# Kernel optimization log

Measured on AMD Instinct MI355X. Metric: run time of the kernel, lower is better.

The kernel has to match this reference:

```python
import math
import jax, jax.numpy as jnp
from jax import lax
import numpy as np

D_MODEL = 1024
BATCH = 2
SEQ = 8192
DEPTH = 4
DEC_BATCH = 128
DEC_SEQ = 8
PAST_LEN = 8192

N_EVEN = (DEPTH + 1) // 2
N_ODD = DEPTH // 2

ML_HEADS = 4
ML_DK = 128
ML_DV = 128
ML_WIDTH = ML_HEADS * ML_DV
ML_CHUNK = 64

SC_WIDTH = D_MODEL // 2
CONV_W = 3

ATT_HEADS = 16
KV_HEADS = 4
HEAD_DIM = 64
GROUP = ATT_HEADS // KV_HEADS
WINDOW = 128
WIN_BUF = min(WINDOW, PAST_LEN)
ROPE_THETA = 10000.0

D_FF = 2816

EPS = 1e-6
IN_A = 4 * ML_WIDTH + 2 * ML_HEADS + 3 * SC_WIDTH
QKV_W = (ATT_HEADS + 2 * KV_HEADS) * HEAD_DIM


def rms_norm(x, g):
    xf = x.astype(jnp.float32)
    y = xf * lax.rsqrt(jnp.mean(xf * xf, axis=-1, keepdims=True) + EPS)
    return (y * g.astype(jnp.float32)).astype(x.dtype)


def rope(x, pos):
    half = HEAD_DIM // 2
    inv = ROPE_THETA ** (-jnp.arange(half, dtype=jnp.float32) / half)
    ang = pos.astype(jnp.float32)[:, None] * inv[None, :]
    cos = jnp.cos(ang)[:, None, :]
    sin = jnp.sin(ang)[:, None, :]
    xf = x.astype(jnp.float32)
    x1, x2 = xf[..., :half], xf[..., half:]
    return jnp.concatenate([x1 * cos - x2 * sin, x2 * cos + x1 * sin], axis=-1).astype(x.dtype)


def causal_conv(u, prev, w):
    S = u.shape[1]
    up = jnp.concatenate([prev.astype(u.dtype), u], axis=1)
    y = up[:, 0:S] * w[0]
    for j in range(1, CONV_W):
        y = y + up[:, j:j + S] * w[j]
    return y, up[:, S:]


def mlstm_chunk_step(carry, inp):
    C, n, m = carry
    q, k, v, ig, lf = inp
    L = q.shape[-2]
    causal = jnp.tril(jnp.ones((L, L), dtype=bool))
    b = jnp.cumsum(lf, axis=-1)
    dlog = jnp.where(causal, b[..., :, None] - b[..., None, :] + ig[..., None, :], -jnp.inf)
    g = b + m[..., None]
    m_t = jnp.maximum(jnp.max(dlog, axis=-1), g)
    w = jnp.exp(dlog - m_t[..., None])
    wg = jnp.exp(g - m_t)
    s = jnp.einsum('bhtd,bhsd->bhts', q, k) * w
    num = wg[..., None] * jnp.einsum('bhtd,bhde->bhte', q, C) + jnp.einsum('bhts,bhse->bhte', s, v)
    den = wg * jnp.einsum('bhtd,bhd->bht', q, n) + jnp.sum(s, axis=-1)
    h = num / jnp.maximum(jnp.abs(den), jnp.exp(-m_t))[..., None]
    bL = b[..., -1]
    a = bL[..., None] - b + ig
    m_new = jnp.maximum(bL + m, jnp.max(a, axis=-1))
    wc = jnp.exp(bL + m - m_new)
    ws = jnp.exp(a - m_new[..., None])
    C_new = wc[..., None, None] * C + jnp.einsum('bhs,bhsd,bhse->bhde', ws, k, v)
    n_new = wc[..., None] * n + jnp.einsum('bhs,bhsd->bhd', ws, k)
    return (C_new, n_new, m_new), h


def mlstm(q, k, v, ig, lf, C0, n0, m0):
    B, H, S, _ = q.shape
    L = math.gcd(S, ML_CHUNK)
    NC = S // L

    def chunks(a):
        return jnp.moveaxis(a.reshape((B, H, NC, L) + a.shape[3:]), 2, 0)

    (C, n, m), h = lax.scan(mlstm_chunk_step, (C0, n0, m0),
                            (chunks(q), chunks(k), chunks(v), chunks(ig), chunks(lf)))
    h = jnp.moveaxis(h, 0, 2).reshape(B, H, S, h.shape[-1])
    return h, C, n, m


def mixer_ab(h, C0, n0, m0, sc_prev, w_in, b_if, out_norm, conv_w, w_out):
    B, S, _ = h.shape
    f32 = jnp.float32
    z = h @ w_in
    splits = [int(i) for i in np.cumsum([ML_WIDTH] * 4 + [2 * ML_HEADS] + [SC_WIDTH] * 2)]
    zq, zk, zv, zo, zg, zb, zc, zx = jnp.split(z, splits, axis=-1)

    def heads(a):
        return a.reshape(B, S, ML_HEADS, -1).transpose(0, 2, 1, 3).astype(f32)

    gates = (zg.astype(f32) + b_if.astype(f32)).transpose(0, 2, 1)
    ig = gates[:, :ML_HEADS]
    lf = jax.nn.log_sigmoid(gates[:, ML_HEADS:])
    hm, C, n, m = mlstm(heads(zq), heads(zk) * (ML_DK ** -0.5), heads(zv), ig, lf,
                        C0.astype(f32), n0.astype(f32), m0.astype(f32))
    hm = rms_norm(hm.transpose(0, 2, 1, 3).astype(h.dtype), out_norm.reshape(ML_HEADS, ML_DV))
    hm = (hm * jax.nn.sigmoid(zo).reshape(B, S, ML_HEADS, ML_DV)).reshape(B, S, ML_WIDTH)
    u, sc_new = causal_conv(zc * zx, sc_prev, conv_w)
    y = jnp.concatenate([hm, zb * u], axis=-1) @ w_out
    return y, C, n, m, sc_new


def qkv_heads(h, w_qkv, q_norm, k_norm, pos):
    B, S, _ = h.shape
    z = h @ w_qkv
    q, k, v = jnp.split(z, [ATT_HEADS * HEAD_DIM, (ATT_HEADS + KV_HEADS) * HEAD_DIM], axis=-1)
    q = rope(rms_norm(q.reshape(B, S, ATT_HEADS, HEAD_DIM), q_norm), pos)
    k = rope(rms_norm(k.reshape(B, S, KV_HEADS, HEAD_DIM), k_norm), pos)
    v = v.reshape(B, S, KV_HEADS, HEAD_DIM)
    return q, k, v


def sink_attention(q, k, v, mask, sink):
    s = jnp.einsum('...tkgd,...skd->...kgts', q, k).astype(jnp.float32) * (HEAD_DIM ** -0.5)
    s = jnp.where(mask, s, -jnp.inf)
    sk = jnp.broadcast_to(sink.astype(jnp.float32).reshape(KV_HEADS, GROUP, 1, 1), s.shape[:-1] + (1,))
    p = jax.nn.softmax(jnp.concatenate([s, sk], axis=-1), axis=-1)[..., :-1]
    return jnp.einsum('...kgts,...skd->...tkgd', p.astype(v.dtype), v)


def attn_prompt(h, w_qkv, q_norm, k_norm, sink, w_out):
    B, S, _ = h.shape
    pos = jnp.arange(S, dtype=jnp.int32)
    q, k, v = qkv_heads(h, w_qkv, q_norm, k_norm, pos)
    NB = S // WINDOW
    qb = q.reshape(B, NB, WINDOW, KV_HEADS, GROUP, HEAD_DIM)

    def with_prev(a):
        ab = a.reshape(B, NB, WINDOW, KV_HEADS, HEAD_DIM)
        prev = jnp.concatenate([jnp.zeros_like(ab[:, :1]), ab[:, :-1]], axis=1)
        return jnp.concatenate([prev, ab], axis=2)

    blk = jnp.arange(NB)[:, None, None]
    qpos = blk * WINDOW + jnp.arange(WINDOW)[None, :, None]
    kpos = (blk - 1) * WINDOW + jnp.arange(2 * WINDOW)[None, None, :]
    d = qpos - kpos
    mask = (d >= 0) & (d < WINDOW) & (kpos >= 0)
    o = sink_attention(qb, with_prev(k), with_prev(v), mask[:, None, None], sink)
    y = o.reshape(B, S, ATT_HEADS * HEAD_DIM) @ w_out
    return y, k[:, S - WIN_BUF:], v[:, S - WIN_BUF:]


def attn_sample(h, buf_k, buf_v, w_qkv, q_norm, k_norm, sink, w_out):
    B, L, _ = h.shape
    WB = buf_k.shape[1]
    pos = PAST_LEN + jnp.arange(L, dtype=jnp.int32)
    q, k, v = qkv_heads(h, w_qkv, q_norm, k_norm, pos)
    kk = jnp.concatenate([buf_k.astype(k.dtype), k], axis=1)
    vv = jnp.concatenate([buf_v.astype(v.dtype), v], axis=1)
    kpos = PAST_LEN - WB + jnp.arange(WB + L, dtype=jnp.int32)
    d = pos[:, None] - kpos[None, :]
    mask = (d >= 0) & (d < WINDOW)
    o = sink_attention(q.reshape(B, L, KV_HEADS, GROUP, HEAD_DIM), kk, vv, mask, sink)
    y = o.reshape(B, L, ATT_HEADS * HEAD_DIM) @ w_out
    return y, kk[:, L:], vv[:, L:]


def conv_ffn(h, prev, w_up, conv_w, w_down):
    u = h @ w_up
    u, new_prev = causal_conv(u, prev, conv_w)
    g, a = jnp.split(u, 2, axis=-1)
    return (jax.nn.silu(g) * a) @ w_down, new_prev


def run_trunk(x, c, prompt, st_C, st_n, st_m, st_sc, st_wk, st_wv, st_ffn,
              norm1, norm2, w_ada, b_ada, a_w_in, a_b_if, a_out_norm, a_conv_w, a_w_out,
              c_w_qkv, c_q_norm, c_k_norm, c_sink, c_w_out, f_w_up, f_conv_w, f_w_down):
    Cs, ns, ms, scs, wks, wvs, ffs = [], [], [], [], [], [], []
    for l in range(DEPTH):
        mod = jax.nn.silu(c) @ w_ada[l] + b_ada[l]
        sh1, sc1, g1, sh2, sc2, g2 = jnp.split(mod[:, None, :], 6, axis=-1)
        h = rms_norm(x, norm1[l]) * (1 + sc1) + sh1
        if l % 2 == 0:
            i = l // 2
            y, C, n, m, sc_new = mixer_ab(h, st_C[i], st_n[i], st_m[i], st_sc[i], a_w_in[i], a_b_if[i],
                                          a_out_norm[i], a_conv_w[i], a_w_out[i])
            Cs.append(C)
            ns.append(n)
            ms.append(m)
            scs.append(sc_new)
        else:
            j = l // 2
            if prompt:
                y, wk, wv = attn_prompt(h, c_w_qkv[j], c_q_norm[j], c_k_norm[j], c_sink[j], c_w_out[j])
            else:
                y, wk, wv = attn_sample(h, st_wk[j], st_wv[j], c_w_qkv[j], c_q_norm[j], c_k_norm[j],
                                        c_sink[j], c_w_out[j])
            wks.append(wk)
            wvs.append(wv)
        x = x + g1 * y
        h = rms_norm(x, norm2[l]) * (1 + sc2) + sh2
        y, fp = conv_ffn(h, st_ffn[l], f_w_up[l], f_conv_w[l], f_w_down[l])
        ffs.append(fp)
        x = x + g2 * y
    return (x, jnp.stack(Cs), jnp.stack(ns), jnp.stack(ms), jnp.stack(scs),
            jnp.stack(wks), jnp.stack(wvs), jnp.stack(ffs))


def setup_inputs(seed: int = 0) -> dict:
    key = jax.random.key(seed)
    ks = iter(jax.random.split(key, 40))
    nrm = lambda shape, s=1.0: jax.random.normal(next(ks), shape, jnp.float32) * s
    D = D_MODEL
    b_if = jnp.concatenate([nrm((N_EVEN, ML_HEADS), 0.1),
                            3.0 + nrm((N_EVEN, ML_HEADS), 0.5)], axis=-1)
    return {
        'x_prompt': nrm((BATCH, SEQ, D)),
        'x_sample': nrm((DEC_BATCH, DEC_SEQ, D)),
        'c_prompt': nrm((BATCH, D)),
        'c_sample': nrm((DEC_BATCH, D)),
        'state_mlstm_C': nrm((N_EVEN, DEC_BATCH, ML_HEADS, ML_DK, ML_DV), 0.1),
        'state_mlstm_n': nrm((N_EVEN, DEC_BATCH, ML_HEADS, ML_DK), 0.3),
        'state_mlstm_m': nrm((N_EVEN, DEC_BATCH, ML_HEADS), 1.0),
        'state_sconv': nrm((N_EVEN, DEC_BATCH, CONV_W - 1, SC_WIDTH)),
        'cache_win_k': nrm((N_ODD, DEC_BATCH, WIN_BUF, KV_HEADS, HEAD_DIM)),
        'cache_win_v': nrm((N_ODD, DEC_BATCH, WIN_BUF, KV_HEADS, HEAD_DIM)),
        'state_ffn_conv': nrm((DEPTH, DEC_BATCH, CONV_W - 1, 2 * D_FF)),
        'norm1': 1.0 + nrm((DEPTH, D), 0.02),
        'norm2': 1.0 + nrm((DEPTH, D), 0.02),
        'w_ada': nrm((DEPTH, D, 6 * D), 0.5 * D ** -0.5),
        'b_ada': nrm((DEPTH, 6 * D), 0.02),
        'a_w_in': nrm((N_EVEN, D, IN_A), D ** -0.5),
        'a_b_if': b_if,
        'a_out_norm': 1.0 + nrm((N_EVEN, ML_WIDTH), 0.02),
        'a_conv_w': nrm((N_EVEN, CONV_W, SC_WIDTH), CONV_W ** -0.5),
        'a_w_out': nrm((N_EVEN, ML_WIDTH + SC_WIDTH, D), (ML_WIDTH + SC_WIDTH) ** -0.5),
        'c_w_qkv': nrm((N_ODD, D, QKV_W), D ** -0.5),
        'c_q_norm': 1.0 + nrm((N_ODD, HEAD_DIM), 0.02),
        'c_k_norm': 1.0 + nrm((N_ODD, HEAD_DIM), 0.02),
        'c_sink': nrm((N_ODD, ATT_HEADS), 0.5),
        'c_w_out': nrm((N_ODD, ATT_HEADS * HEAD_DIM, D), (ATT_HEADS * HEAD_DIM) ** -0.5),
        'f_w_up': nrm((DEPTH, D, 2 * D_FF), D ** -0.5),
        'f_conv_w': nrm((DEPTH, CONV_W, 2 * D_FF), CONV_W ** -0.5),
        'f_w_down': nrm((DEPTH, D_FF, D), D_FF ** -0.5),
# ... rest of the reference not shown
```

## Files before the change

### kernel.hip

```cpp
#include <hip/hip_runtime.h>
#include <hip/hip_cooperative_groups.h>
#include <cstdio>
#include <cstdint>
namespace cg = cooperative_groups;
__device__ __forceinline__ int otid() { int t = threadIdx.x; asm volatile("" : "+v"(t)); return t; }
__device__ __forceinline__ int obid() { int b = blockIdx.x; asm volatile("" : "+s"(b)); return b; }
__device__ __forceinline__ float shx(float v, int o) { const int l = otid() & 63; return __builtin_bit_cast(float, __builtin_amdgcn_ds_bpermute((l ^ o) << 2, __builtin_bit_cast(int, v))); }
__device__ __forceinline__ float shi(float v, int src) { return __builtin_bit_cast(float, __builtin_amdgcn_ds_bpermute(src << 2, __builtin_bit_cast(int, v))); }
__device__ __forceinline__ float shup(float v, int o) { const int l = otid() & 63; const int src = l >= o ? l - o : l; return __builtin_bit_cast(float, __builtin_amdgcn_ds_bpermute(src << 2, __builtin_bit_cast(int, v))); }
namespace pg8 {
#define PG8_LAS __attribute__((address_space(3)))
typedef unsigned short bf16_t;
typedef short bf16x8 __attribute__((ext_vector_type(8)));
typedef float f32x4 __attribute__((ext_vector_type(4)));
typedef unsigned u32x4 __attribute__((ext_vector_type(4)));
constexpr int BM = 256, BK = 64, HALF = 128, HTB = HALF * BK * 2  , STAGE_BYTES = 8 * HTB, NXCD = 8, WGM = 8;

__host__ __device__ __forceinline__ int lds_byte(int r, int c) { const int st = (r >> 4) * 2 + (c >> 5), rr = r & 15, cc = c & 31, ob = rr * 64 + cc * 2; return st * 1024 + (ob ^ (((ob >> 9) & 1) << 5)); }
__host__ __device__ __forceinline__ void stage_rc(int b, int& R, int& C) { const int st = b / 1024, sb = b % 1024, swz = sb ^ (((sb >> 9) & 1) << 5); R = (st >> 1) * 16 + swz / 64; C = (st & 1) * 32 + (swz % 64) / 2; }
__host__ __device__ __forceinline__ int perm32(int rho) { const int n = rho >> 4, i = rho & 15; return 8 * (i >> 2) + 4 * n + (i & 3); }

struct Unit { int pm, pn; };
struct Gemm { const bf16_t* A; const bf16_t* Bt; int M, N, K; };

// ... 532 lines not shown
    if (wave == 0) {
        const float ig = G[(size_t)(r0 + lane) * 8 + h], lf = logsigmoidf(G[(size_t)(r0 + lane) * 8 + 4 + h]);
        const float bs = scan_add(lf, lane), bL = shi(bs, 63);
        const float a = bL - bs + ig, amax = wave_max(a);
        ws_l[lane] = __expf(a - amax);
        if (lane == 0) { float* CS = (float*)(p.ws + WS_CS); CS[item * 2] = bL; CS[item * 2 + 1] = amax; }
    }
    __syncthreads();
    { u32x4 wv[4];
#pragma unroll
      for (int it = 0; it < 4; ++it) { const int q = tid + it * NTHR, which = q >> 10, idx = q & 1023, s = idx & 63, ch = idx >> 6; wv[it] = *(const u32x4*)(Z + (size_t)(r0 + s) * ZW + (which ? 1024 : 512) + h * 128 + ch * 8); }
#pragma unroll
      for (int it = 0; it < 4; ++it) { const int q = tid + it * NTHR, which = q >> 10, idx = q & 1023, s = idx & 63, ch = idx >> 6; const u32x4 w = wv[it];
        bf16* dst = (which ? vT : kT) + (ch * 8) * 72 + s;
        if (which) {
            dst[0 * 72] = (bf16)(w.x & 0xffff); dst[1 * 72] = (bf16)(w.x >> 16); dst[2 * 72] = (bf16)(w.y & 0xffff); dst[3 * 72] = (bf16)(w.y >> 16);
            dst[4 * 72] = (bf16)(w.z & 0xffff); dst[5 * 72] = (bf16)(w.z >> 16); dst[6 * 72] = (bf16)(w.w & 0xffff); dst[7 * 72] = (bf16)(w.w >> 16);
        } else { const float sc = ws_l[s] * KSCALE;
            dst[0 * 72] = (bf16)f2bf(bflo(w.x) * sc); dst[1 * 72] = (bf16)f2bf(bfhi(w.x) * sc); dst[2 * 72] = (bf16)f2bf(bflo(w.y) * sc); dst[3 * 72] = (bf16)f2bf(bfhi(w.y) * sc);
            dst[4 * 72] = (bf16)f2bf(bflo(w.z) * sc); dst[5 * 72] = (bf16)f2bf(bfhi(w.z) * sc); dst[6 * 72] = (bf16)f2bf(bflo(w.w) * sc); dst[7 * 72] = (bf16)f2bf(bfhi(w.w) * sc); } } }
    __syncthreads();
    f32x4 acc[8];
#pragma unroll
    for (int mt = 0; mt < 8; ++mt) acc[mt] = (f32x4){0.f, 0.f, 0.f, 0.f};
#pragma unroll
    for (int ks = 0; ks < 2; ++ks) { const bf16x8 B = *(const bf16x8*)(vT + (16 * wave + fr) * 72 + 32 * ks + 8 * fq);
#pragma unroll
        for (int mt = 0; mt < 8; ++mt) { const bf16x8 A = *(const bf16x8*)(kT + (16 * mt + fr) * 72 + 32 * ks + 8 * fq); acc[mt] = __builtin_amdgcn_mfma_f32_16x16x32_bf16(A, B, acc[mt], 0, 0, 0); } }
    bf16* dCt = (bf16*)(p.ws + WS_DCT) + (size_t)item * 16384;
#pragma unroll
    for (int mt = 0; mt < 8; ++mt) *(u32x2*)(dCt + (16 * wave + fr) * 128 + 16 * mt + 4 * fq) = (u32x2){pk2_sw(acc[mt][0], acc[mt][1]), pk2_sw(acc[mt][2], acc[mt][3])};
    if (tid < 128) { float s = 0.f;
        for (int t = 0; t < 64; ++t) s += bf2f(kT[tid * 72 + t]);
        ((float*)(p.ws + WS_DN))[item * 128 + tid] = s; }
    __syncthreads();
}

__device__ __forceinline__ void mlstm_scan(const Params& p, int i) {
    const float* CS = (const float*)(p.ws + WS_CS); const bf16* dCt = (const bf16*)(p.ws + WS_DCT); const float* DN = (const float*)(p.ws + WS_DN);
    bf16* CSt = (bf16*)(p.ws + WS_CST); float* NS = (float*)(p.ws + WS_NS); float* MS = (float*)(p.ws + WS_MS);
    for (int idx = obid() * NTHR + otid(); idx < 8 * 16384; idx += gridDim.x * NTHR) {
        const int bh = idx >> 14, e = idx & 16383;
        float C = 0.f, m = 0.f, nacc = 0.f;
        float dv[16], dnv[16], dv2[16], dnv2[16];
#define SC_LD(D, DNV, c0_) do { _Pragma("unroll") for (int k_ = 0; k_ < 16; ++k_) { D[k_] = bf2f(dCt[(size_t)(bh * 128 + (c0_) + k_) * 16384 + e]); DNV[k_] = (e < 128) ? DN[(bh * 128 + (c0_) + k_) * 128 + e] : 0.f; } } while (0)
#define SC_RUN(D, DNV, c0_) do { _Pragma("unroll") for (int k_ = 0; k_ < 16; ++k_) { const int item = bh * 128 + (c0_) + k_; const float bL = CS[item * 2], amax = CS[item * 2 + 1]; \
                CSt[(size_t)item * 16384 + e] = (bf16)f2bf(C); if (e < 128) NS[item * 128 + e] = nacc; if (e == 0) MS[item] = m; \
                const float mn = fmaxf(bL + m, amax), f1 = __expf(bL + m - mn), f2 = __expf(amax - mn); C = f1 * C + f2 * D[k_]; nacc = f1 * nacc + f2 * DNV[k_]; m = mn; } } while (0)
        SC_LD(dv, dnv, 0);
        for (int c0 = 0; c0 < 128; c0 += 32) {
            SC_LD(dv2, dnv2, c0 + 16);
            SC_RUN(dv, dnv, c0);
            if (c0 + 32 < 128) SC_LD(dv, dnv, c0 + 32);
            SC_RUN(dv2, dnv2, c0 + 16);
        }
#undef SC_LD
#undef SC_RUN
        const int b = bh >> 2, h = bh & 3; const size_t sidx = (size_t)((i * 2 + b) * 4 + h);
        p.out[O_PC + sidx * 16384 + (size_t)(e & 127) * 128 + (e >> 7)] = C;
        if (e < 128) p.out[O_PN + sidx * 128 + e] = nacc;
        if (e == 0) p.out[O_PM + sidx] = m;
    }
}

__device__ __forceinline__ void mlstm_out(const Params& p, int i, int item, unsigned char* smem) {
    const int tid = otid(), lane = tid & 63, wave = tid >> 6, fr = lane & 15, fq = lane >> 4;
    const int b = item >> 9, h = (item >> 7) & 3, c = item & 127, r0 = b * SEQL + c * 64;
    float* d_l = (float*)smem;
    float* M_l = d_l + 64;
    float* wg_l = d_l + 128;
    float* mt_l = d_l + 192;
    float* den_l = d_l + 256;
    float* rs_l = d_l + 320;
    float* qn_l = d_l + 448;
    bf16* q_l = (bf16*)(smem + 2048);
    bf16* k_l = q_l + 64 * 136;
    bf16* vT = k_l + 64 * 136;
    bf16* Sw = vT + 128 * 72;
    float* hbuf = (float*)(Sw + 64 * 72);
    const float* G = (const float*)(p.ws + WS_GATES);
    const bf16* Z = (const bf16*)(p.ws + WS_ZU);
    bf16x8 Bc[4];
    { const bf16* cp = (const bf16*)(p.ws + WS_CST) + (size_t)item * 16384 + (16 * wave + fr) * 128 + 8 * fq;
#pragma unroll
      for (int ks = 0; ks < 4; ++ks) Bc[ks] = *(const bf16x8*)(cp + 32 * ks); }
    if (wave == 0) {
        const float ig = G[(size_t)(r0 + lane) * 8 + h], lf = logsigmoidf(G[(size_t)(r0 + lane) * 8 + 4 + h]);
        const float bs = scan_add(lf, lane), d = ig - bs, gmax = scan_max(d, lane);
        const float mc = ((const float*)(p.ws + WS_MS))[item];
        const float Mt = fmaxf(mc, gmax);
        d_l[lane] = d; M_l[lane] = Mt; wg_l[lane] = __expf(mc - Mt); mt_l[lane] = bs + Mt;
    }
    { u32x4 wv[6];
#pragma unroll
      for (int it = 0; it < 6; ++it) { const int q = tid + it * NTHR, which = q >> 10, idx = q & 1023, s = (which == 2) ? (idx & 63) : (idx >> 4), ch = (which == 2) ? (idx >> 6) : (idx & 15); wv[it] = *(const u32x4*)(Z + (size_t)(r0 + s) * ZW + which * 512 + h * 128 + ch * 8); }
#pragma unroll
      for (int it = 0; it < 6; ++it) { const int q = tid + it * NTHR, which = q >> 10, idx = q & 1023, s = (which == 2) ? (idx & 63) : (idx >> 4), ch = (which == 2) ? (idx >> 6) : (idx & 15); const u32x4 w = wv[it];
        if (which == 0) *(u32x4*)(q_l + s * 136 + ch * 8) = w;
        else if (which == 1) { u32x4 o; o.x = pk2(bflo(w.x) * KSCALE, bfhi(w.x) * KSCALE); o.y = pk2(bflo(w.y) * KSCALE, bfhi(w.y) * KSCALE);
            o.z = pk2(bflo(w.z) * KSCALE, bfhi(w.z) * KSCALE); o.w = pk2(bflo(w.w) * KSCALE, bfhi(w.w) * KSCALE); *(u32x4*)(k_l + s * 136 + ch * 8) = o; }
        else { bf16* dst = vT + (ch * 8) * 72 + s;
            dst[0 * 72] = (bf16)(w.x & 0xffff); dst[1 * 72] = (bf16)(w.x >> 16); dst[2 * 72] = (bf16)(w.y & 0xffff); dst[3 * 72] = (bf16)(w.y >> 16);
            dst[4 * 72] = (bf16)(w.z & 0xffff); dst[5 * 72] = (bf16)(w.z >> 16); dst[6 * 72] = (bf16)(w.w & 0xffff); dst[7 * 72] = (bf16)(w.w >> 16); } } }
    __syncthreads();
    {
        const int mt = wave >> 1, nt0 = 2 * (wave & 1);
        f32x4 a2[2] = {(f32x4){0.f, 0.f, 0.f, 0.f}, (f32x4){0.f, 0.f, 0.f, 0.f}};
#pragma unroll
        for (int ks = 0; ks < 4; ++ks) { const bf16x8 A = *(const bf16x8*)(q_l + (16 * mt + fr) * 136 + 32 * ks + 8 * fq);
#pragma unroll
            for (int n = 0; n < 2; ++n) { const bf16x8 B = *(const bf16x8*)(k_l + (16 * (nt0 + n) + fr) * 136 + 32 * ks + 8 * fq); a2[n] = __builtin_amdgcn_mfma_f32_16x16x32_bf16(A, B, a2[n], 0, 0, 0); } }
        float rsum[4] = {0.f, 0.f, 0.f, 0.f};
#pragma unroll
        for (int n = 0; n < 2; ++n) { const int s = 16 * (nt0 + n) + fr; const float ds = d_l[s];
#pragma unroll
            for (int j = 0; j < 4; ++j) { const int t = 16 * mt + 4 * fq + j; const float wv = (s <= t) ? __expf(ds - M_l[t]) : 0.f; const float val = a2[n][j] * wv; rsum[j] += val; Sw[t * 72 + s] = (bf16)f2bf(val); } }
#pragma unroll
        for (int j = 0; j < 4; ++j) { float v = rsum[j]; v += shx(v, 1); v += shx(v, 2); v += shx(v, 4); v += shx(v, 8); if (fr == 0) rs_l[(wave & 1) * 64 + 16 * mt + 4 * fq + j] = v; }
        { const int t = tid >> 3, part = tid & 7; const float* NS = (const float*)(p.ws + WS_NS) + item * 128 + part * 16;
          const u32x4 qa = *(const u32x4*)(q_l + t * 136 + part * 16), qb = *(const u32x4*)(q_l + t * 136 + part * 16 + 8);
          const f32x4 n0 = *(const f32x4*)NS, n1 = *(const f32x4*)(NS + 4), n2 = *(const f32x4*)(NS + 8), n3 = *(const f32x4*)(NS + 12);
          float v = bflo(qa.x) * n0.x + bfhi(qa.x) * n0.y + bflo(qa.y) * n0.z + bfhi(qa.y) * n0.w + bflo(qa.z) * n1.x + bfhi(qa.z) * n1.y + bflo(qa.w) * n1.z + bfhi(qa.w) * n1.w
                  + bflo(qb.x) * n2.x + bfhi(qb.x) * n2.y + bflo(qb.y) * n2.z + bfhi(qb.y) * n2.w + bflo(qb.z) * n3.x + bfhi(qb.z) * n3.y + bflo(qb.w) * n3.z + bfhi(qb.w) * n3.w;
          v += shx(v, 1); v += shx(v, 2); v += shx(v, 4); if (part == 0) qn_l[t] = v; }
    }
    __syncthreads();
    if (tid < 64) { const int t = tid; const float den = wg_l[t] * qn_l[t] + (rs_l[t] + rs_l[64 + t]); den_l[t] = __builtin_amdgcn_rcpf(fmaxf(fabsf(den), __expf(-mt_l[t]))); }
    f32x4 acc[4];
#pragma unroll
    for (int mt = 0; mt < 4; ++mt) acc[mt] = (f32x4){0.f, 0.f, 0.f, 0.f};
#pragma unroll
    for (int ks = 0; ks < 4; ++ks) { const bf16x8 B = Bc[ks];
#pragma unroll
        for (int mt = 0; mt < 4; ++mt) { const bf16x8 A = *(const bf16x8*)(q_l + (16 * mt + fr) * 136 + 32 * ks + 8 * fq); acc[mt] = __builtin_amdgcn_mfma_f32_16x16x32_bf16(A, B, acc[mt], 0, 0, 0); } }
#pragma unroll
    for (int mt = 0; mt < 4; ++mt)
#pragma unroll
        for (int j = 0; j < 4; ++j) acc[mt][j] *= wg_l[16 * mt + 4 * fq + j];
#pragma unroll
    for (int ks = 0; ks < 2; ++ks) { const bf16x8 B = *(const bf16x8*)(vT + (16 * wave + fr) * 72 + 32 * ks + 8 * fq);
#pragma unroll
        for (int mt = 0; mt < 4; ++mt) { const bf16x8 A = *(const bf16x8*)(Sw + (16 * mt + fr) * 72 + 32 * ks + 8 * fq); acc[mt] = __builtin_amdgcn_mfma_f32_16x16x32_bf16(A, B, acc[mt], 0, 0, 0); } }
    __syncthreads();
#pragma unroll
    for (int mt = 0; mt < 4; ++mt)
#pragma unroll
        for (int j = 0; j < 4; ++j) { const int t = 16 * mt + 4 * fq + j; hbuf[t * 132 + 16 * wave + fr] = acc[mt][j] * den_l[t]; }
    __syncthreads();
    { unsigned zo[8]; const f32x2 on = *(const f32x2*)(p.in[17] + i * 512 + h * 128 + 2 * lane);
#pragma unroll
      for (int tt = 0; tt < 8; ++tt) zo[tt] = *(const unsigned*)(Z + (size_t)(r0 + 8 * wave + tt) * ZW + 1536 + h * 128 + 2 * lane);
#pragma unroll
      for (int tt = 0; tt < 8; ++tt) { const int t = 8 * wave + tt; const f32x2 hv = *(const f32x2*)(hbuf + t * 132 + 2 * lane); head_out(p, i, h, r0 + t, lane, hv.x, hv.y, zo[tt], on); } }
    __syncthreads();
}

__device__ __forceinline__ void mlstm_sample(const Params& p, int i, int item, unsigned char* smem) {
    const int tid = otid(), lane = tid & 63, wave = tid >> 6;
    const int s = item >> 2, h = item & 3, r0 = RP + 8 * s;
    float* qq = (float*)smem;
    float* kk = qq + 1024;
    float* vv = kk + 1024;
    float* qT = vv + 1024;
    float* kwT = qT + 1024;
    float* part = kwT + 1024;
    float* S_l = part + 4096;
    float* sc = S_l + 64;
    const bf16* Z = (const bf16*)(p.ws + WS_ZU);
    const float* G = (const float*)(p.ws + WS_GATES);
    const size_t sidx = (size_t)((i * 128 + s) * 4 + h);
    const float* n0 = p.in[5] + sidx * 128;
    { bf16 zv[6];
#pragma unroll
      for (int it = 0; it < 6; ++it) { const int q = tid + it * NTHR, which = q >> 10, t = (q >> 7) & 7, d = q & 127; zv[it] = Z[(size_t)(r0 + t) * ZW + which * 512 + h * 128 + d]; }
#pragma unroll
      for (int it = 0; it < 6; ++it) { const int q = tid + it * NTHR, which = q >> 10; float v = bf2f(zv[it]); if (which == 1) v *= KSCALE; qq[q] = v; } }
    if (wave == 0) {
        const int t = lane & 7;
        const float ig = G[(size_t)(r0 + t) * 8 + h], lf = logsigmoidf(G[(size_t)(r0 + t) * 8 + 4 + h]);
        float bs = 0.f;
        for (int u = 0; u < 8; ++u) { const float x = shi(lf, u); if (u <= t) bs += x; }
        const float d = ig - bs; float gmax = -INFINITY;
        for (int u = 0; u < 8; ++u) { const float x = shi(d, u); if (u <= t) gmax = fmaxf(gmax, x); }
        const float m0 = p.in[6][sidx];
        const float Mt = fmaxf(m0, gmax), bL = shi(bs, 7), a = bL - bs + ig;
        float amax = -INFINITY;
        for (int u = 0; u < 8; ++u) amax = fmaxf(amax, shi(a, u));
        const float mnew = fmaxf(bL + m0, amax);
        if (lane < 8) { sc[t] = d; sc[8 + t] = Mt; sc[16 + t] = __expf(m0 - Mt); sc[24 + t] = bs + Mt; sc[32 + t] = __expf(a - mnew); }
        if (lane == 0) { sc[56] = __expf(bL + m0 - mnew); sc[57] = mnew; }
    }
    __syncthreads();
    { const int pr = tid >> 3, part = tid & 7, t = pr >> 3, u = pr & 7; float dot = 0.f;
#pragma unroll
        for (int d = 0; d < 16; ++d) dot += qq[t * 128 + part * 16 + d] * kk[u * 128 + part * 16 + d];
        dot += shx(dot, 1); dot += shx(dot, 2); dot += shx(dot, 4);
        if (part == 0) S_l[pr] = (u <= t) ? dot * __expf(sc[u] - sc[8 + t]) : 0.f; }
    if (tid < 64) { const int t = tid >> 3, part = tid & 7; float dot = 0.f;
#pragma unroll
        for (int d = 0; d < 16; ++d) dot += qq[t * 128 + part * 16 + d] * n0[part * 16 + d];
        dot += shx(dot, 1); dot += shx(dot, 2); dot += shx(dot, 4);
        if (part == 0) sc[40 + t] = dot; }
    for (int idx = tid; idx < 1024; idx += NTHR) { const int dk = idx >> 3, t = idx & 7; qT[idx] = qq[t * 128 + dk]; kwT[idx] = kk[t * 128 + dk] * sc[32 + t]; }
    __syncthreads();
    if (tid < 8) { float rs = 0.f; for (int u = 0; u < 8; ++u) rs += S_l[tid * 8 + u];
        const float den = sc[16 + tid] * sc[40 + tid] + rs; sc[48 + tid] = fmaxf(fabsf(den), __expf(-sc[24 + tid])); }
    {
        const int e = tid & 127, g = tid >> 7; const float wc = sc[56];
        float vr[8], acc[8];
#pragma unroll
        for (int u = 0; u < 8; ++u) { vr[u] = vv[u * 128 + e]; acc[u] = 0.f; }
        const float* Cin = p.in[4] + sidx * 16384; float* Cout = p.out + O_SC + sidx * 16384;
        float cin[32];
#pragma unroll
        for (int k = 0; k < 32; ++k) cin[k] = Cin[(g * 32 + k) * 128 + e];
#pragma unroll
        for (int k = 0; k < 32; ++k) { const int dk = g * 32 + k; const float cv = cin[k];
            const f32x4 q0 = *(const f32x4*)(qT + dk * 8), q1 = *(const f32x4*)(qT + dk * 8 + 4), k0 = *(const f32x4*)(kwT + dk * 8), k1 = *(const f32x4*)(kwT + dk * 8 + 4);
            acc[0] += q0.x * cv; acc[1] += q0.y * cv; acc[2] += q0.z * cv; acc[3] += q0.w * cv; acc[4] += q1.x * cv; acc[5] += q1.y * cv; acc[6] += q1.z * cv; acc[7] += q1.w * cv;
            float cn = wc * cv;
            cn += k0.x * vr[0] + k0.y * vr[1] + k0.z * vr[2] + k0.w * vr[3] + k1.x * vr[4] + k1.y * vr[5] + k1.z * vr[6] + k1.w * vr[7];
            Cout[dk * 128 + e] = cn; }
#pragma unroll
        for (int u = 0; u < 8; ++u) part[(g * 8 + u) * 128 + e] = acc[u];
        if (tid < 128) { float nn = wc * n0[tid];
#pragma unroll
            for (int u = 0; u < 8; ++u) nn += kwT[tid * 8 + u];
            p.out[O_SN + sidx * 128 + tid] = nn; }
        if (tid == 0) p.out[O_SM + sidx] = sc[57];
    }
    __syncthreads();
    {
        const int t = wave; float hv[2];
        const unsigned zo = *(const unsigned*)(Z + (size_t)(r0 + t) * ZW + 1536 + h * 128 + 2 * lane); const f32x2 on = *(const f32x2*)(p.in[17] + i * 512 + h * 128 + 2 * lane);
#pragma unroll
        for (int k = 0; k < 2; ++k) { const int e = 2 * lane + k;
            float num = (part[(0 * 8 + t) * 128 + e] + part[(1 * 8 + t) * 128 + e]) + (part[(2 * 8 + t) * 128 + e] + part[(3 * 8 + t) * 128 + e]);
            num *= sc[16 + t];
#pragma unroll
            for (int u = 0; u < 8; ++u) num += S_l[t * 8 + u] * vv[u * 128 + e];
            hv[k] = num / sc[48 + t]; }
        head_out(p, i, h, r0 + t, lane, hv[0], hv[1], zo, on);
    }
    __syncthreads();
}

__device__ __forceinline__ void shortconv(const Params& p, int i) {
    const bf16* Z = (const bf16*)(p.ws + WS_ZU); bf16* CAT = (bf16*)(p.ws + WS_CAT);
    const float* cw = p.in[18] + i * 3 * 512;
    for (int idx = obid() * NTHR + otid(); idx < R * 64; idx += gridDim.x * NTHR) {
        const int row = idx >> 6, ch = (idx & 63) * 8;
        const bool prm = row < RP; const int t = prm ? (row & (SEQL - 1)) : ((row - RP) & 7), S = prm ? SEQL : 8, sq = prm ? (row >> 13) : ((row - RP) >> 3);
        float pr[3][8];
#pragma unroll
        for (int j = 0; j < 3; ++j) { const int tt = t - 2 + j;
            if (tt >= 0) { const bf16* zr = Z + (size_t)(row - 2 + j) * ZW; const u32x4 a = *(const u32x4*)(zr + 2560 + ch), b = *(const u32x4*)(zr + 3072 + ch);
                pr[j][0] = bflo(a.x) * bflo(b.x); pr[j][1] = bfhi(a.x) * bfhi(b.x); pr[j][2] = bflo(a.y) * bflo(b.y); pr[j][3] = bfhi(a.y) * bfhi(b.y);
                pr[j][4] = bflo(a.z) * bflo(b.z); pr[j][5] = bfhi(a.z) * bfhi(b.z); pr[j][6] = bflo(a.w) * bflo(b.w); pr[j][7] = bfhi(a.w) * bfhi(b.w); }
            else if (!prm) { const float* st = p.in[7] + ((size_t)(i * 128 + sq) * 2 + (2 + tt)) * 512 + ch; const f32x4 a = *(const f32x4*)st, b = *(const f32x4*)(st + 4);
                pr[j][0] = a.x; pr[j][1] = a.y; pr[j][2] = a.z; pr[j][3] = a.w; pr[j][4] = b.x; pr[j][5] = b.y; pr[j][6] = b.z; pr[j][7] = b.w; }
            else {
#pragma unroll
                for (int e = 0; e < 8; ++e) pr[j][e] = 0.f; } }
        const u32x4 zb = *(const u32x4*)(Z + (size_t)row * ZW + 2048 + ch);
        float zbf[8] = {bflo(zb.x), bfhi(zb.x), bflo(zb.y), bfhi(zb.y), bflo(zb.z), bfhi(zb.z), bflo(zb.w), bfhi(zb.w)};
        float o[8];
#pragma unroll
        for (int e = 0; e < 8; ++e) o[e] = zbf[e] * (cw[ch + e] * pr[0][e] + cw[512 + ch + e] * pr[1][e] + cw[1024 + ch + e] * pr[2][e]);
        *(u32x4*)(CAT + (size_t)row * DM + 512 + ch) = (u32x4){pk2(o[0], o[1]), pk2(o[2], o[3]), pk2(o[4], o[5]), pk2(o[6], o[7])};
        if (t >= S - 2) { float* dst = p.out + (prm ? O_PSC + ((size_t)(i * 2 + sq) * 2 + (t - (S - 2))) * 512 : O_SSC + ((size_t)(i * 128 + sq) * 2 + (t - (S - 2))) * 512) + ch;
            *(f32x4*)dst = (f32x4){pr[2][0], pr[2][1], pr[2][2], pr[2][3]}; *(f32x4*)(dst + 4) = (f32x4){pr[2][4], pr[2][5], pr[2][6], pr[2][7]}; }
    }
}

__device__ __forceinline__ void unpack8(const u32x4 w, float (&v)[8]) { v[0] = bflo(w.x); v[1] = bfhi(w.x); v[2] = bflo(w.y); v[3] = bfhi(w.y); v[4] = bflo(w.z); v[5] = bfhi(w.z); v[6] = bflo(w.w); v[7] = bfhi(w.w); }
__device__ __forceinline__ void ld8f(const float* s, float (&v)[8]) { const f32x4 a = *(const f32x4*)s, b = *(const f32x4*)(s + 4); v[0] = a.x; v[1] = a.y; v[2] = a.z; v[3] = a.w; v[4] = b.x; v[5] = b.y; v[6] = b.z; v[7] = b.w; }
__device__ __forceinline__ void st8f(float* d, const float (&v)[8]) { *(f32x4*)d = (f32x4){v[0], v[1], v[2], v[3]}; *(f32x4*)(d + 4) = (f32x4){v[4], v[5], v[6], v[7]}; }

__device__ __forceinline__ void cache_shift(const Params& p, int jl, int bsel, int nsel) {
    const int tid = otid();
    for (int idx = bsel * NTHR + tid; idx < 2 * 128 * 7680; idx += nsel * NTHR) { const int kv = idx / (128 * 7680), r = idx - kv * (128 * 7680), s = r / 7680, q = r - s * 7680;
        const float* src = (kv ? p.in[9] : p.in[8]) + ((size_t)(jl * 128 + s) * 128 + 8) * 256 + 4 * q; float* dst = p.out + (kv ? O_SWV : O_SWK) + ((size_t)(jl * 128 + s) * 128) * 256 + 4 * q;
        *(f32x4*)dst = *(const f32x4*)src; }
}

template <int NH>
__device__ __forceinline__ void attn_wave(const bf16* K_l, const bf16* Vt_l, int ldvt, int kt0, const bf16x8 (*Bq)[2], int qidx, int kmin, const float* sinkp, bf16* orow, bool store, int fr, int fq) {
    f32x4 s[NH][9];
    float sk[NH], mx[NH];
#pragma unroll
    for (int h = 0; h < NH; ++h) { sk[h] = sinkp[h] * 1.4426950408889634f; mx[h] = sk[h]; }
#pragma unroll
    for (int kt = 0; kt < 9; ++kt) {
        const bf16x8 A0 = *(const bf16x8*)(K_l + (16 * (kt0 + kt) + fr) * 72 + 8 * fq), A1 = *(const bf16x8*)(K_l + (16 * (kt0 + kt) + fr) * 72 + 32 + 8 * fq);
#pragma unroll
        for (int h = 0; h < NH; ++h) { f32x4 a = (f32x4){0.f, 0.f, 0.f, 0.f};
            a = __builtin_amdgcn_mfma_f32_16x16x32_bf16(A0, Bq[h][0], a, 0, 0, 0); a = __builtin_amdgcn_mfma_f32_16x16x32_bf16(A1, Bq[h][1], a, 0, 0, 0);
#pragma unroll
            for (int j = 0; j < 4; ++j) { const int kidx = 16 * (kt0 + kt) + 4 * fq + j;
                const bool valid = (kt == 0) ? ((kidx > qidx - 128) && (kidx >= kmin)) : (kt == 8) ? (kidx <= qidx) : (kidx >= kmin);
                a[j] = valid ? a[j] * 0.18033688011112042f : -INFINITY; mx[h] = fmaxf(mx[h], a[j]); }
            s[h][kt] = a; } }
    float inv[NH];
#pragma unroll
    for (int h = 0; h < NH; ++h) { mx[h] = fmaxf(mx[h], shx(mx[h], 16)); mx[h] = fmaxf(mx[h], shx(mx[h], 32)); }
#pragma unroll
// ... 89 lines not shown
__device__ __forceinline__ void ffnfix_phase(const Params& p, int l) {
    const bf16* UB = (const bf16*)(p.ws + WS_UB); bf16* ACT = (bf16*)(p.ws + WS_ACT);
    const float* cw = p.in[26] + (size_t)l * 3 * FF2;
    for (int idx = obid() * NTHR + otid(); idx < 256 * 352; idx += gridDim.x * NTHR) {
        const int hr = idx / 352, cc = idx - hr * 352, col = cc * 8, hh = hr >> 1, rr = hr & 1;
        const bool seqstart = (hh & 63) == 0;
        const bf16* own0 = UB + (size_t)(hh * 4 + 0) * FF2; const bf16* own1 = UB + (size_t)(hh * 4 + 1) * FF2;
        const bf16* pm2 = UB + (size_t)((hh - 1) * 4 + 2) * FF2; const bf16* pm1 = UB + (size_t)((hh - 1) * 4 + 3) * FF2;
        float g2[8], g1[8], g0[8], a2[8], a1[8], a0[8];
        if (rr == 0) {
            if (seqstart) {
#pragma unroll
                for (int e = 0; e < 8; ++e) { g2[e] = 0.f; g1[e] = 0.f; a2[e] = 0.f; a1[e] = 0.f; } }
            else { unpack8(*(const u32x4*)(pm2 + col), g2); unpack8(*(const u32x4*)(pm2 + FF + col), a2); unpack8(*(const u32x4*)(pm1 + col), g1); unpack8(*(const u32x4*)(pm1 + FF + col), a1); }
            unpack8(*(const u32x4*)(own0 + col), g0); unpack8(*(const u32x4*)(own0 + FF + col), a0);
        } else {
            if (seqstart) {
#pragma unroll
                for (int e = 0; e < 8; ++e) { g2[e] = 0.f; a2[e] = 0.f; } }
            else { unpack8(*(const u32x4*)(pm1 + col), g2); unpack8(*(const u32x4*)(pm1 + FF + col), a2); }
            unpack8(*(const u32x4*)(own0 + col), g1); unpack8(*(const u32x4*)(own0 + FF + col), a1);
            unpack8(*(const u32x4*)(own1 + col), g0); unpack8(*(const u32x4*)(own1 + FF + col), a0);
        }
        float wg[3][8], wa[3][8];
#pragma unroll
        for (int j = 0; j < 3; ++j) { ld8f(cw + j * FF2 + col, wg[j]); ld8f(cw + j * FF2 + FF + col, wa[j]); }
        float o[8];
#pragma unroll
        for (int e = 0; e < 8; ++e) { const float cgv = wg[0][e] * g2[e] + wg[1][e] * g1[e] + wg[2][e] * g0[e], cav = wa[0][e] * a2[e] + wa[1][e] * a1[e] + wa[2][e] * a0[e]; o[e] = cgv * sigmoidf_(cgv) * cav; }
        *(u32x4*)(ACT + (size_t)(hh * 128 + rr) * FF + col) = (u32x4){pk2(o[0], o[1]), pk2(o[2], o[3]), pk2(o[4], o[5]), pk2(o[6], o[7])};
    }
    for (int idx = obid() * NTHR + otid(); idx < 4 * (FF2 / 8); idx += gridDim.x * NTHR) { const int br = idx / (FF2 / 8), c = (idx - br * (FF2 / 8)) * 8, b = br >> 1, r = br & 1;
        float v[8]; unpack8(*(const u32x4*)(UB + (size_t)((64 * b + 63) * 4 + 2 + r) * FF2 + c), v);
        st8f(p.out + O_PFFN + ((size_t)(l * 2 + b) * 2 + r) * FF2 + c, v); }
}

#define XB_TMO      128
#define XB_XCNT(j)  (256  + 64 * (j))
#define XB_XSUB(j)  (1280 + 64 * (j))
#define XB_XGEN(j)  (2304 + 64 * (j))
#define XB_TOP      3328
#define XB_TOPGEN   3392
#define XCD_BAR_WORDS 3456
#define XB_SPIN_CAP (1u << 18)

__device__ __forceinline__ unsigned xb_ld(unsigned* p)              { return __hip_atomic_load(p, __ATOMIC_RELAXED, __HIP_MEMORY_SCOPE_AGENT); }
__device__ __forceinline__ unsigned xb_add(unsigned* p, unsigned v) { return __hip_atomic_fetch_add(p, v, __ATOMIC_RELAXED, __HIP_MEMORY_SCOPE_AGENT); }
__device__ __forceinline__ unsigned xb_xcc_id() { return (unsigned)__builtin_amdgcn_s_getreg((3 << 11) | 20) & 0xFu; }
#define XB_SPIN(cond, bar) do { unsigned _sp = 0; while (cond) { __builtin_amdgcn_s_sleep(1); \
    if ((++_sp & 255u) == 0u) { if (xb_ld(&(bar)[XB_TMO])) break; if (_sp > XB_SPIN_CAP) { atomicAdd(&(bar)[XB_TMO], 1u); break; } } } } while (0)

struct XcdBarrier {
    unsigned* bar; unsigned x;
    volatile LAS unsigned* st;
};

__device__ __forceinline__ XcdBarrier xcd_barrier_post(unsigned* bar, volatile LAS unsigned* st) {
    XcdBarrier b; b.bar = bar; b.x = xb_xcc_id(); b.st = st;
    if (threadIdx.x == 0) (void)xb_add(&bar[XB_XCNT(b.x)], 1u);
    return b;
}
__device__ __forceinline__ void xcd_barrier_complete(unsigned* bar, unsigned x, unsigned& nloc, unsigned& nx) {
    const unsigned G = gridDim.x * gridDim.y * gridDim.z;
    unsigned sum, cnt, mine, sp = 0u;
    for (;;) {
        sum = 0u; cnt = 0u; mine = 0u;
#pragma unroll
        for (unsigned j = 0; j < 16; ++j) { const unsigned c = xb_ld(&bar[XB_XCNT(j)]); sum += c; cnt += (c > 0u) ? 1u : 0u; mine = (j == x) ? c : mine; }
        if (sum == G) break;
        __builtin_amdgcn_s_sleep(1);
        if ((++sp & 255u) == 0u) { if (xb_ld(&bar[XB_TMO])) break; if (sp > XB_SPIN_CAP) { atomicAdd(&bar[XB_TMO], 1u); break; } }
    }
    nloc = mine > 0u ? mine : 1u; nx = cnt > 0u ? cnt : 1u;
}

__device__ __forceinline__ void xcd_barrier(const XcdBarrier& b) {
    asm volatile("s_waitcnt vmcnt(0)" ::: "memory");
    __syncthreads();
    if (threadIdx.x == 0) {
        unsigned* bar = b.bar;
        __builtin_amdgcn_s_waitcnt(0);
        unsigned nloc = b.st[0], nx = b.st[1];
        if (nloc == 0u) { xcd_barrier_complete(bar, b.x, nloc, nx); b.st[0] = nloc; b.st[1] = nx; }
        const unsigned old = xb_add(&bar[XB_XSUB(b.x)], 1u);
        const unsigned gen = old / nloc;
        if (old + 1u == (gen + 1u) * nloc) {
            __builtin_amdgcn_fence(__ATOMIC_RELEASE, "agent");
            asm volatile("s_waitcnt vmcnt(0)" ::: "memory");
            const unsigned og = xb_add(&bar[XB_TOP], 1u);
            const unsigned tg = og / nx;
            if (og + 1u == (tg + 1u) * nx) xb_add(&bar[XB_TOPGEN], 1u);
            else XB_SPIN(xb_ld(&bar[XB_TOPGEN]) == tg, bar);
            __builtin_amdgcn_fence(__ATOMIC_ACQUIRE, "agent");
            xb_add(&bar[XB_XGEN(b.x)], 1u);
            asm volatile("s_waitcnt vmcnt(0)" ::: "memory");
        } else {
            XB_SPIN(xb_ld(&bar[XB_XGEN(b.x)]) == gen, bar);
            __builtin_amdgcn_fence(__ATOMIC_ACQUIRE, "agent");
            asm volatile("s_waitcnt vmcnt(0)" ::: "memory");
        }
    }
    __syncthreads();
}

__global__ void __launch_bounds__(NTHR, 2) mega(Params p) {
    extern __shared__ __attribute__((aligned(16))) unsigned char lds[];
    cg::grid_group grid = cg::this_grid();
    unsigned char* ws = p.ws;
    volatile LAS unsigned* bst = (volatile LAS unsigned*)((LAS unsigned char*)lds + 147392);
    if (threadIdx.x < 2) bst[threadIdx.x] = 0u;
    __syncthreads();
    XcdBarrier bar; bar.bar = (unsigned*)ws; bar.x = 0; bar.st = bst;
    if (p.hi - p.lo > 1) bar = xcd_barrier_post((unsigned*)ws, bst);
    for (int step = p.lo; step < p.hi; ++step) {
        int nrep = 1; bool skip = false;
        if (step == 0) nrep += (PROBE_PRE & 1); else if (step == 1) nrep += (PROBE_PRE >> 1) & 1; else { const int l_ = (step - 2) / 10, st_ = (step - 2) % 10; nrep += (((l_ & 1) ? PROBE_ODD : PROBE_EVEN) >> st_) & 1; }
        for (int rep = 0; rep < nrep; ++rep) {
            if (PROBE_BAR == 2 && rep > 0) xcd_barrier(bar);
        if (step == 0) prologue(p, lds);
        else if (step == 1) {
            pg8::Gemm g{(const pg8::bf16_t*)(ws + WS_AC), (const pg8::bf16_t*)(ws + WS_ZU), 256, MODW, DM}; pg8::StaticOrder S; S.init(256, MODW, gridDim.x, obid());
            EpiMod E{(float*)(ws + WS_MOD), p.in[14]};
            pg8::gemm_phase<EpiMod, pg8::StaticOrder, true, true>((PG8_LAS unsigned char*)lds, g, S, E);
        } else {
            const int l = (step - 2) / 10, st = (step - 2) % 10; const bool even = !(l & 1); const int i = l >> 1;
            if (st == 0) norm_phase(p, l, 1, lds);
            else if (st == 6) norm_phase(p, l, 2, lds);
            else if (st == 1 || st == 5 || st == 7 || st == 9) {
                pg8::Gemm g; EpiMain E; E.X = p.out; E.O = (bf16*)(ws + WS_ZU); E.gate = nullptr; E.ldc = 0; E.mode = 0; E.cw = nullptr; E.stp = nullptr; E.sout = nullptr; E.qn = nullptr; E.kn = nullptr; E.lyr = i; E.wsb = ws;
                if (st == 1) { g.A = (const pg8::bf16_t*)(ws + WS_H); g.M = R; g.K = DM;
                    if (even) { g.Bt = (const pg8::bf16_t*)(ws + WS_WIN) + (size_t)i * ZW * DM; g.N = ZW; E.ldc = ZW; } else { g.Bt = (const pg8::bf16_t*)(ws + WS_WQKV) + (size_t)i * QKVW * DM; g.N = QKVW; E.ldc = QKVW; E.mode = 3;
                        E.qn = p.in[21] + i * 64; E.kn = p.in[22] + i * 64; } }
                else if (st == 5) { g.A = (const pg8::bf16_t*)(ws + WS_CAT); g.M = RP; g.K = DM; g.N = DM; g.Bt = (const pg8::bf16_t*)(ws + (even ? WS_WAO : WS_WCO)) + (size_t)i * DM * DM;
                    E.mode = 1; E.gate = (const float*)(ws + WS_MOD) + l * 6144 + 2048; }
                else if (st == 7) { g.A = (const pg8::bf16_t*)(ws + WS_H); g.M = R; g.K = DM; g.N = FF2; g.Bt = (const pg8::bf16_t*)(ws + WS_WUP) + (size_t)l * FF2 * DM; E.mode = 2;
                    E.cw = p.in[26] + (size_t)l * 3 * FF2; E.stp = p.in[10] + (size_t)l * 128 * 2 * FF2; E.sout = p.out + O_SFFN + (size_t)l * 128 * 2 * FF2; }
                else { g.A = (const pg8::bf16_t*)(ws + WS_ACT); g.M = RP; g.K = FF; g.N = DM; g.Bt = (const pg8::bf16_t*)(ws + WS_WDN) + (size_t)l * DM * FF; E.mode = 1; E.gate = (const float*)(ws + WS_MOD) + l * 6144 + 5120; }
                if (rep > 0 && E.mode == 1) { E.mode = 0; E.O = (bf16*)(ws + WS_H); E.ldc = DM; }
                if (rep > 0 && E.mode == 1) { E.mode = 0; E.O = (bf16*)(ws + WS_H); E.ldc = DM; }
                pg8::StaticOrder S; S.init(g.M, g.N, gridDim.x, obid());
                pg8::gemm_phase<EpiMain, pg8::StaticOrder, true, true>((PG8_LAS unsigned char*)lds, g, S, E);
                if (E.mode == 3 && rep == 0) { const int G_ = gridDim.x, n2 = S.nwg - G_;
                    if (n2 > 0 && n2 < G_) { if (obid() >= n2) cache_shift(p, i, obid() - n2, G_ - n2); } else cache_shift(p, i, obid(), G_); }
                if (E.mode == 1) mini_gemm((const bf16*)g.A, (const bf16*)g.Bt, g.K, p.out, E.gate, lds);
            }
            else if (st == 2) {
                if (even) { const int G_ = gridDim.x; int il = obid(), is = obid();
                    for (int k = 0; il < 1024 || is < 512; ++k) { const bool do_s = (is < 512) && ((k & 1) || il >= 1024);
                        if (do_s) { mlstm_sample(p, i, is, lds); is += G_; } else { mlstm_local(p, i, il, lds); il += G_; } }
                    shortconv(p, i); }
                else { skip = true; continue; }
            }
            else if (st == 3) { if (even) mlstm_scan(p, i); else attn_phase(p, i, lds); }
            else if (st == 4) { if (!even) { skip = true; continue; } for (int it = obid(); it < 1024; it += gridDim.x) mlstm_out(p, i, it, lds); }
            else if (st == 8) ffnfix_phase(p, l);
        }
        }
        if (skip) continue;
        if (step + 1 < p.hi) { if (step == 0) grid.sync(); else { xcd_barrier(bar); if (PROBE_BAR == 1) xcd_barrier(bar); } }
    }
}

#ifndef NLAUNCH_MODE
#define NLAUNCH_MODE 1
#endif
extern "C" void kernel_launch(void* const* d_in, const int* in_sizes, int n_in, void* d_out, int out_size, void* d_ws, size_t ws_size, hipStream_t stream) {
    static int grid = 0;
    if (grid == 0) {
        if (n_in != 28 || (size_t)out_size != O_END || ws_size < WS_END) { fprintf(stderr, "kernel_launch: unexpected shapes: n_in %d out %d ws %zu\n", n_in, out_size, ws_size); grid = -1; return; }
        int dev = 0, cus = 0, per_cu = 0;
        hipGetDevice(&dev); hipDeviceGetAttribute(&cus, hipDeviceAttributeMultiprocessorCount, dev);
        if (hipFuncSetAttribute((const void*)mega, hipFuncAttributeMaxDynamicSharedMemorySize, LDS_BYTES) != hipSuccess) { fprintf(stderr, "kernel_launch: hipFuncSetAttribute failed\n"); grid = -1; return; }
        if (hipOccupancyMaxActiveBlocksPerMultiprocessor(&per_cu, (const void*)mega, NTHR, LDS_BYTES) != hipSuccess || per_cu < 1) { fprintf(stderr, "kernel_launch: occupancy query says %d\n", per_cu); per_cu = 1; }
        (void)hipGetLastError();
        grid = cus * 1;
    }
    if (grid < 0) return;
    Params p{};
    for (int k = 0; k < 28; ++k) p.in[k] = (const float*)d_in[k];
    p.out = (float*)d_out; p.ws = (unsigned char*)d_ws;
    const int NSTEPS = 42;
    if (hipMemsetAsync(d_ws, 0, 16384, stream) != hipSuccess) { fprintf(stderr, "memset failed\n"); return; }
#if NLAUNCH_MODE == 1
    p.lo = 0; p.hi = NSTEPS;
    void* args[] = {&p};
    hipError_t e = hipLaunchCooperativeKernel((const void*)mega, dim3(grid), dim3(NTHR), args, LDS_BYTES, stream);
    if (e != hipSuccess) fprintf(stderr, "cooperative launch failed: %s (grid %d)\n", hipGetErrorString(e), grid);
#else
    for (int s = 0; s < NSTEPS; ++s) { if (s >= 2 && ((s - 2) % 10) == 4 && (((s - 2) / 10) & 1)) continue; p.lo = s; p.hi = s + 1; hipLaunchKernelGGL(mega, dim3(grid), dim3(NTHR), LDS_BYTES, stream, p); }
#endif
}
```

Before: 2.874 ms.

## Process two mLSTM output chunks per workgroup with 8 waves split in halves

Adds mlstm_out2, which has each workgroup handle two mLSTM chunk items at once. Each half of the block (4 waves) takes one item in its own 64KB LDS region, and each wave covers two 16-column value tiles instead of one. The intra-chunk output phase now iterates with stride 2*grid. This is meant to use the full block of 8 waves and cut the number of serial item iterations per block. The costs are higher register pressure from keeping both B fragments resident, larger LDS use, and idle half-blocks when the item count is odd relative to the grid.

```diff
diff --git a/kernel.hip b/kernel.hip
--- a/kernel.hip
+++ b/kernel.hip
@@ -708,6 +708,113 @@
       for (int tt = 0; tt < 8; ++tt) zo[tt] = *(const unsigned*)(Z + (size_t)(r0 + 8 * wave + tt) * ZW + 1536 + h * 128 + 2 * lane);
 #pragma unroll
       for (int tt = 0; tt < 8; ++tt) { const int t = 8 * wave + tt; const f32x2 hv = *(const f32x2*)(hbuf + t * 132 + 2 * lane); head_out(p, i, h, r0 + t, lane, hv.x, hv.y, zo[tt], on); } }
+    __syncthreads();
+}
+
+__device__ __forceinline__ void mlstm_out2(const Params& p, int i, int itA, int itB, unsigned char* smem) {
+    const int tid = otid(), lane = tid & 63, wave = tid >> 6, fr = lane & 15, fq = lane >> 4, hh = wave >> 2, wl = wave & 3, tl = tid & 255;
+    const int item_ = hh ? itB : itA; const bool active = item_ < 1024; const int item = active ? item_ : 0;
+    const int b = item >> 9, h = (item >> 7) & 3, c = item & 127, r0 = b * SEQL + c * 64;
+    unsigned char* sb = smem + hh * 65536;
+    float* d_l = (float*)sb;
+    float* M_l = d_l + 64;
+    float* wg_l = d_l + 128;
+    float* mt_l = d_l + 192;
+    float* den_l = d_l + 256;
+    float* rs_l = d_l + 320;
+    float* qn_l = d_l + 384;
+    bf16* q_l = (bf16*)(sb + 2048);
+    bf16* k_l = q_l + 64 * 136;
+    float* hbuf = (float*)(sb + 2048);
+    bf16* vT = k_l + 64 * 136;
+    bf16* Sw = vT + 128 * 72;
+    const float* G = (const float*)(p.ws + WS_GATES);
+    const bf16* Z = (const bf16*)(p.ws + WS_ZU);
+    bf16x8 Bc[2][4];
+#pragma unroll
+    for (int n = 0; n < 2; ++n) { const bf16* cp = (const bf16*)(p.ws + WS_CST) + (size_t)item * 16384 + (16 * (2 * wl + n) + fr) * 128 + 8 * fq;
+#pragma unroll
+        for (int ks = 0; ks < 4; ++ks) Bc[n][ks] = *(const bf16x8*)(cp + 32 * ks); }
+    if (wl == 0) {
+        const float ig = G[(size_t)(r0 + lane) * 8 + h], lf = logsigmoidf(G[(size_t)(r0 + lane) * 8 + 4 + h]);
+        const float bs = scan_add(lf, lane), d = ig - bs, gmax = scan_max(d, lane);
+        const float mc = ((const float*)(p.ws + WS_MS))[item];
+        const float Mt = fmaxf(mc, gmax);
+        d_l[lane] = d; M_l[lane] = Mt; wg_l[lane] = __expf(mc - Mt); mt_l[lane] = bs + Mt;
+    }
+    { u32x4 wv[12];
+#pragma unroll
+      for (int it = 0; it < 12; ++it) { const int q = tl + it * 256, which = q >> 10, idx = q & 1023, s = (which == 2) ? (idx & 63) : (idx >> 4), ch = (which == 2) ? (idx >> 6) : (idx & 15); wv[it] = *(const u32x4*)(Z + (size_t)(r0 + s) * ZW + which * 512 + h * 128 + ch * 8); }
+#pragma unroll
+      for (int it = 0; it < 12; ++it) { const int q = tl + it * 256, which = q >> 10, idx = q & 1023, s = (which == 2) ? (idx & 63) : (idx >> 4), ch = (which == 2) ? (idx >> 6) : (idx & 15); const u32x4 w = wv[it];
+        if (which == 0) *(u32x4*)(q_l + s * 136 + ch * 8) = w;
+        else if (which == 1) { u32x4 o; o.x = pk2(bflo(w.x) * KSCALE, bfhi(w.x) * KSCALE); o.y = pk2(bflo(w.y) * KSCALE, bfhi(w.y) * KSCALE);
+            o.z = pk2(bflo(w.z) * KSCALE, bfhi(w.z) * KSCALE); o.w = pk2(bflo(w.w) * KSCALE, bfhi(w.w) * KSCALE); *(u32x4*)(k_l + s * 136 + ch * 8) = o; }
+        else { bf16* dst = vT + (ch * 8) * 72 + s;
+            dst[0 * 72] = (bf16)(w.x & 0xffff); dst[1 * 72] = (bf16)(w.x >> 16); dst[2 * 72] = (bf16)(w.y & 0xffff); dst[3 * 72] = (bf16)(w.y >> 16);
+            dst[4 * 72] = (bf16)(w.z & 0xffff); dst[5 * 72] = (bf16)(w.z >> 16); dst[6 * 72] = (bf16)(w.w & 0xffff); dst[7 * 72] = (bf16)(w.w >> 16); } } }
+    __syncthreads();
+    {
+        const int mt = wl;
+        f32x4 a4[4];
+#pragma unroll
+        for (int n = 0; n < 4; ++n) a4[n] = (f32x4){0.f, 0.f, 0.f, 0.f};
+#pragma unroll
+        for (int ks = 0; ks < 4; ++ks) { const bf16x8 A = *(const bf16x8*)(q_l + (16 * mt + fr) * 136 + 32 * ks + 8 * fq);
+#pragma unroll
+            for (int n = 0; n < 4; ++n) if (n <= mt) { const bf16x8 B = *(const bf16x8*)(k_l + (16 * n + fr) * 136 + 32 * ks + 8 * fq); a4[n] = __builtin_amdgcn_mfma_f32_16x16x32_bf16(A, B, a4[n], 0, 0, 0); } }
+        float rsum[4] = {0.f, 0.f, 0.f, 0.f};
+#pragma unroll
+        for (int n = 0; n < 4; ++n) { const int s = 16 * n + fr; const float ds = d_l[s];
+#pragma unroll
+            for (int j = 0; j < 4; ++j) { const int t = 16 * mt + 4 * fq + j; const float wv = (s <= t) ? __expf(ds - M_l[t]) : 0.f; const float val = a4[n][j] * wv; rsum[j] += val; Sw[t * 72 + s] = (bf16)f2bf(val); } }
+#pragma unroll
+        for (int j = 0; j < 4; ++j) { float v = rsum[j]; v += shx(v, 1); v += shx(v, 2); v += shx(v, 4); v += shx(v, 8); if (fr == 0) rs_l[16 * mt + 4 * fq + j] = v; }
+        { const int t = tl >> 2, part = tl & 3; const float* NS = (const float*)(p.ws + WS_NS) + item * 128 + part * 32; float v = 0.f;
+#pragma unroll
+          for (int g = 0; g < 4; ++g) { const u32x4 qa = *(const u32x4*)(q_l + t * 136 + part * 32 + 8 * g); const f32x4 n0 = *(const f32x4*)(NS + 8 * g), n1 = *(const f32x4*)(NS + 8 * g + 4);
+              v += bflo(qa.x) * n0.x + bfhi(qa.x) * n0.y + bflo(qa.y) * n0.z + bfhi(qa.y) * n0.w + bflo(qa.z) * n1.x + bfhi(qa.z) * n1.y + bflo(qa.w) * n1.z + bfhi(qa.w) * n1.w; }
+          v += shx(v, 1); v += shx(v, 2); if (part == 0) qn_l[t] = v; }
+    }
+    __syncthreads();
+    if (tl < 64) { const int t = tl; const float den = wg_l[t] * qn_l[t] + rs_l[t]; den_l[t] = __builtin_amdgcn_rcpf(fmaxf(fabsf(den), __expf(-mt_l[t]))); }
+    f32x4 acc[2][4];
+#pragma unroll
+    for (int n = 0; n < 2; ++n)
+#pragma unroll
+        for (int mt = 0; mt < 4; ++mt) acc[n][mt] = (f32x4){0.f, 0.f, 0.f, 0.f};
+#pragma unroll
+    for (int ks = 0; ks < 4; ++ks)
+#pragma unroll
+        for (int mt = 0; mt < 4; ++mt) { const bf16x8 A = *(const bf16x8*)(q_l + (16 * mt + fr) * 136 + 32 * ks + 8 * fq);
+#pragma unroll
+            for (int n = 0; n < 2; ++n) acc[n][mt] = __builtin_amdgcn_mfma_f32_16x16x32_bf16(A, Bc[n][ks], acc[n][mt], 0, 0, 0); }
+#pragma unroll
+    for (int mt = 0; mt < 4; ++mt)
+#pragma unroll
+        for (int j = 0; j < 4; ++j) { const float wgv = wg_l[16 * mt + 4 * fq + j]; acc[0][mt][j] *= wgv; acc[1][mt][j] *= wgv; }
+#pragma unroll
+    for (int ks = 0; ks < 2; ++ks)
+#pragma unroll
+        for (int mt = 0; mt < 4; ++mt) { const bf16x8 A = *(const bf16x8*)(Sw + (16 * mt + fr) * 72 + 32 * ks + 8 * fq);
+#pragma unroll
+            for (int n = 0; n < 2; ++n) { const bf16x8 B = *(const bf16x8*)(vT + (16 * (2 * wl + n) + fr) * 72 + 32 * ks + 8 * fq); acc[n][mt] = __builtin_amdgcn_mfma_f32_16x16x32_bf16(A, B, acc[n][mt], 0, 0, 0); } }
+    __syncthreads();
+#pragma unroll
+    for (int n = 0; n < 2; ++n)
+#pragma unroll
+        for (int mt = 0; mt < 4; ++mt)
+#pragma unroll
+            for (int j = 0; j < 4; ++j) { const int t = 16 * mt + 4 * fq + j; hbuf[t * 132 + 16 * (2 * wl + n) + fr] = acc[n][mt][j] * den_l[t]; }
+    __syncthreads();
+    { unsigned zo[16]; const f32x2 on = *(const f32x2*)(p.in[17] + i * 512 + h * 128 + 2 * lane);
+#pragma unroll
+      for (int tt = 0; tt < 16; ++tt) zo[tt] = *(const unsigned*)(Z + (size_t)(r0 + 16 * wl + tt) * ZW + 1536 + h * 128 + 2 * lane);
+#pragma unroll
+      for (int tt = 0; tt < 16; ++tt) { const int t = 16 * wl + tt; const f32x2 hv = *(const f32x2*)(hbuf + t * 132 + 2 * lane);
+          const float ss = wave_sum(hv.x * hv.x + hv.y * hv.y); const float rstd = rsqrtf(ss * (1.f / 128.f) + EPS);
+          if (active) { unsigned* CAT = (unsigned*)((bf16*)(p.ws + WS_CAT) + (size_t)(r0 + t) * DM + h * 128);
+              CAT[lane] = pk2(hv.x * rstd * on.x * sigmoidf_(bflo(zo[tt])), hv.y * rstd * on.y * sigmoidf_(bfhi(zo[tt]))); } } }
     __syncthreads();
 }
 
@@ -1103,7 +1210,7 @@
                 else { skip = true; continue; }
             }
             else if (st == 3) { if (even) mlstm_scan(p, i); else attn_phase(p, i, lds); }
-            else if (st == 4) { if (!even) { skip = true; continue; } for (int it = obid(); it < 1024; it += gridDim.x) mlstm_out(p, i, it, lds); }
+            else if (st == 4) { if (!even) { skip = true; continue; } for (int it = obid(); it < 1024; it += 2 * gridDim.x) mlstm_out2(p, i, it, it + gridDim.x, lds); }
             else if (st == 8) ffnfix_phase(p, l);
         }
         }
```

Result: no change. 2.859 ms (-0.5%).
